# Kernel tuning notes

Hardware: AMD Instinct MI355X
Metric: run time of the kernel (lower is better)

Reference implementation:

```python
"""Bidirectional hybrid encoder trunk: interleaved mLSTM / multi-scale pooling token mixers with squared-ReLU MLP channel mixers.

Layer i uses token mixer (i mod 2): 0 = bidirectional mLSTM matrix memory (chunkwise-parallel, stabilised),
1 = multi-scale centred pooling mixer (PoolFormer style). Every layer: x += mixer(RMSNorm(x)); x += MLP(RMSNorm(x)).
A final RMSNorm is applied.

Inputs:  x (BATCH, SEQ, D_MODEL) float32 plus the parameters built in setup_inputs().
Output:  (BATCH, SEQ, D_MODEL).
"""
import jax, jax.numpy as jnp
from jax import lax
import numpy as np

D_MODEL = 1024
BATCH = 8
SEQ = 2048
DEPTH = 2

N_MIXERS = 2
N_MLSTM_LAYERS = (DEPTH + 1) // 2
N_POOL_LAYERS = DEPTH // 2
MLSTM_HEADS = 8
MLSTM_DV = D_MODEL // MLSTM_HEADS
MLSTM_DQK = MLSTM_DV // 2
MLSTM_CHUNK = 64
GATE_SOFTCAP = 15.0
MLSTM_IN_COLS = 2 * MLSTM_HEADS * MLSTM_DQK + 2 * MLSTM_HEADS * MLSTM_DV + 4 * MLSTM_HEADS
POOL_WINDOWS = (2, 4, 8, 16)
POOL_GROUPS = len(POOL_WINDOWS)
POOL_GROUP_DIM = D_MODEL // POOL_GROUPS
D_FF = 4 * D_MODEL
EPS = 1e-6


def _rmsnorm(x, g):
    xf = x.astype(jnp.float32)
    y = xf * lax.rsqrt(jnp.mean(xf * xf, axis=-1, keepdims=True) + EPS)
    return (y * g.astype(jnp.float32)).astype(x.dtype)


def _mlstm_chunkwise(q, k, v, log_i, log_f):
    """One-direction stabilised mLSTM in chunkwise-parallel form.
    q, k: (B,H,S,dk); v: (B,H,S,dv); log_i, log_f: (B,H,S). All float32.
    C_t = f_t C_{t-1} + i_t k_t v_t^T, n_t = f_t n_{t-1} + i_t k_t,
    h_t = (C_t^T q_t) / max(|n_t . q_t|, 1), with running-max stabiliser m.
    """
    B, H, S, dk = q.shape
    dv = v.shape[-1]
    L = MLSTM_CHUNK
    nc = S // L

    def to_chunks(t):
        return jnp.moveaxis(t.reshape((B, H, nc, L) + t.shape[3:]), 2, 0)

    xs = tuple(to_chunks(t) for t in (q, k, v, log_i, log_f))
    lower = jnp.tril(jnp.ones((L, L), dtype=bool))

    def step(carry, inp):
        C, n, m = carry
        qj, kj, vj, ij, fj = inp
        b = jnp.cumsum(fj, axis=-1)
        d = b[..., :, None] - b[..., None, :] + ij[..., None, :]
        d = jnp.where(lower, d, -jnp.inf)
        m_inter = b + m[..., None]
        m_t = jnp.maximum(m_inter, jnp.max(d, axis=-1))
        s = jnp.einsum('bhtd,bhsd->bhts', qj, kj) * jnp.exp(d - m_t[..., None])
        sc = jnp.exp(m_inter - m_t)
        num = jnp.einsum('bhts,bhsv->bhtv', s, vj) + sc[..., None] * jnp.einsum('bhtd,bhdv->bhtv', qj, C)
        den = jnp.sum(s, axis=-1) + sc * jnp.einsum('bhtd,bhd->bht', qj, n)
        h = num / jnp.maximum(jnp.abs(den), jnp.exp(-m_t))[..., None]
        b_last = b[..., -1]
        g = b_last[..., None] - b + ij
        m_new = jnp.maximum(b_last + m, jnp.max(g, axis=-1))
        decay = jnp.exp(b_last + m - m_new)
        wk = jnp.exp(g - m_new[..., None])
        C_new = decay[..., None, None] * C + jnp.einsum('bhs,bhsd,bhsv->bhdv', wk, kj, vj)
        n_new = decay[..., None] * n + jnp.einsum('bhs,bhsd->bhd', wk, kj)
        return (C_new, n_new, m_new), h

    init = (jnp.zeros((B, H, dk, dv), jnp.float32),
            jnp.zeros((B, H, dk), jnp.float32),
            jnp.zeros((B, H), jnp.float32))
    _, hc = lax.scan(step, init, xs)
    return jnp.moveaxis(hc, 0, 2).reshape(B, H, S, dv)


def _mlstm_mixer(u, w_in, gate_b, head_g, w_out):
    B, S, _ = u.shape
    H, dk, dv = MLSTM_HEADS, MLSTM_DQK, MLSTM_DV
    proj = u @ w_in
    cuts = [H * dk, 2 * H * dk, 2 * H * dk + H * dv, 2 * H * dk + 2 * H * dv]
    q, k, v, o, gates = jnp.split(proj, cuts, axis=-1)

    def heads(t, d):
        return t.reshape(B, S, H, d).transpose(0, 2, 1, 3).astype(jnp.float32)

    q = heads(q, dk) * (dk ** -0.5)
    k = heads(k, dk)
    v = heads(v, dv)
    g = gates.astype(jnp.float32) + gate_b.astype(jnp.float32)
    g = GATE_SOFTCAP * jnp.tanh(g / GATE_SOFTCAP)
    g = g.reshape(B, S, 4, H).transpose(2, 0, 3, 1)
    h_fwd = _mlstm_chunkwise(q, k, v, g[0], jax.nn.log_sigmoid(g[1]))

    def flip(t):
        return jnp.flip(t, axis=2)

    h_bwd = flip(_mlstm_chunkwise(flip(q), flip(k), flip(v), flip(g[2]), flip(jax.nn.log_sigmoid(g[3]))))
    h = h_fwd + h_bwd
    h = h * lax.rsqrt(jnp.mean(h * h, axis=-1, keepdims=True) + EPS)
    h = h.transpose(0, 2, 1, 3).reshape(B, S, H * dv) * head_g.astype(jnp.float32)
    h = (h * jax.nn.sigmoid(o.astype(jnp.float32))).astype(u.dtype)
    return h @ w_out


def _centred_mean(a, w):
    """Mean over positions [t - w//2, t + w - w//2) clipped to the sequence (valid-count average). a: (B,S,C)."""
    B, S, C = a.shape
    csum = jnp.concatenate([jnp.zeros((B, 1, C), jnp.float32),
                            jnp.cumsum(a.astype(jnp.float32), axis=1)], axis=1)
    t = np.arange(S)
    lo = np.clip(t - w // 2, 0, S)
    hi = np.clip(t + w - w // 2, 0, S)
    count = (hi - lo).astype(np.float32)
    return (csum[:, hi] - csum[:, lo]) / count[None, :, None]


def _pool_mixer(u, w_in, w_group, w_out, scale):
    B, S, _ = u.shape
    a = u @ w_in
    groups = jnp.split(a, POOL_GROUPS, axis=-1)
    pooled = jnp.stack([_centred_mean(gp, w) - gp.astype(jnp.float32)
                        for gp, w in zip(groups, POOL_WINDOWS)], axis=2)
    mixed = jnp.einsum('bsgc,gcd->bsgd', pooled.astype(u.dtype), w_group).reshape(B, S, D_MODEL)
    return (mixed @ w_out) * scale


def _mlp(u, w1, w2):
    return jnp.square(jax.nn.relu(u @ w1)) @ w2


def setup_inputs(seed: int = 0) -> dict:
    key = jax.random.key(seed)
    ks = jax.random.split(key, 16)
    D = D_MODEL

    def nrm(k, shape, fan_in):
        return jax.random.normal(k, shape, jnp.float32) * (fan_in ** -0.5)

    def gain(k, shape):
        return 1.0 + 0.02 * jax.random.normal(k, shape, jnp.float32)

    x = jax.random.normal(ks[0], (BATCH, SEQ, D), jnp.float32)
    mix_norm_g = gain(ks[1], (DEPTH, D))
    mlp_norm_g = gain(ks[2], (DEPTH, D))
    mlstm_w_in = nrm(ks[3], (N_MLSTM_LAYERS, D, MLSTM_IN_COLS), D)
    f_base = jnp.linspace(3.0, 6.0, MLSTM_HEADS, dtype=jnp.float32)
    zero = jnp.zeros_like(f_base)
    base = jnp.stack([zero, f_base, zero, f_base])[None]
    mlstm_gate_b = (base + 0.1 * jax.random.normal(ks[4], (N_MLSTM_LAYERS, 4, MLSTM_HEADS), jnp.float32)
                    ).reshape(N_MLSTM_LAYERS, 4 * MLSTM_HEADS)
    mlstm_head_g = gain(ks[5], (N_MLSTM_LAYERS, MLSTM_HEADS * MLSTM_DV))
    mlstm_w_out = nrm(ks[6], (N_MLSTM_LAYERS, MLSTM_HEADS * MLSTM_DV, D), MLSTM_HEADS * MLSTM_DV)
    pool_w_in = nrm(ks[7], (N_POOL_LAYERS, D, D), D)
    pool_w_group = nrm(ks[8], (N_POOL_LAYERS, POOL_GROUPS, POOL_GROUP_DIM, POOL_GROUP_DIM), POOL_GROUP_DIM)
    pool_w_out = nrm(ks[9], (N_POOL_LAYERS, D, D), D)
    pool_scale = gain(ks[10], (N_POOL_LAYERS, D))
    mlp_w1 = nrm(ks[11], (DEPTH, D, D_FF), D)
    mlp_w2 = nrm(ks[12], (DEPTH, D_FF, D), D_FF)
    final_norm_g = gain(ks[13], (D,))
    return {'x': x, 'mix_norm_g': mix_norm_g, 'mlp_norm_g': mlp_norm_g,
            'mlstm_w_in': mlstm_w_in, 'mlstm_gate_b': mlstm_gate_b, 'mlstm_head_g': mlstm_head_g,
            'mlstm_w_out': mlstm_w_out, 'pool_w_in': pool_w_in, 'pool_w_group': pool_w_group,
            'pool_w_out': pool_w_out, 'pool_scale': pool_scale, 'mlp_w1': mlp_w1, 'mlp_w2': mlp_w2,
            'final_norm_g': final_norm_g}


def reference(x, mix_norm_g, mlp_norm_g, mlstm_w_in, mlstm_gate_b, mlstm_head_g, mlstm_w_out,
              pool_w_in, pool_w_group, pool_w_out, pool_scale, mlp_w1, mlp_w2, final_norm_g):
    for i in range(DEPTH):
        j = i // N_MIXERS
        u = _rmsnorm(x, mix_norm_g[i])
        if i % N_MIXERS == 0:
            x = x + _mlstm_mixer(u, mlstm_w_in[j], mlstm_gate_b[j], mlstm_head_g[j], mlstm_w_out[j])
        else:
            x = x + _pool_mixer(u, pool_w_in[j], pool_w_group[j], pool_w_out[j], pool_scale[j])
        u = _rmsnorm(x, mlp_norm_g[i])
        x = x + _mlp(u, mlp_w1[i], mlp_w2[i])
    return _rmsnorm(x, final_norm_g)
```

## Files before the change

### kernel.hip

```cpp
#include <hip/hip_runtime.h>
#include <hip/hip_cooperative_groups.h>
#include <cstdio>
#include <cstdint>
namespace cg = cooperative_groups;
#ifndef EXP
#define EXP 0
#endif

#define LAS __attribute__((address_space(3)))
typedef unsigned short bf16_t;
typedef short bf16x8 __attribute__((ext_vector_type(8)));
typedef float f32x4 __attribute__((ext_vector_type(4)));
typedef unsigned u32x4 __attribute__((ext_vector_type(4)));
typedef unsigned u32x2 __attribute__((ext_vector_type(2)));

constexpr int D = 1024, BATCH = 8, SEQ = 2048, M = BATCH * SEQ, NH = 8, DK = 64, DV = 128, FF = 4096;
constexpr int NIN = 3104, NQKVO = 3072;
constexpr float EPS = 1e-6f, SOFTCAP = 15.0f;

constexpr size_t MiB = 1u << 20;
constexpr size_t WS_WIN = 2 * MiB, WS_WO = 9 * MiB, WS_PIN = 11 * MiB, WS_WG = 13 * MiB, WS_PO = 14 * MiB;
constexpr size_t WS_W1 = 16 * MiB  , WS_W2 = 32 * MiB  ;
constexpr size_t WS_U = 48 * MiB;
constexpr size_t WS_BIG = 80 * MiB;
constexpr size_t WS_QKVO = WS_BIG;
constexpr size_t WS_G = WS_BIG + 96 * MiB;
constexpr size_t WS_HB = WS_BIG + 98 * MiB;
constexpr size_t WS_H1 = WS_BIG;
constexpr size_t WS_PA = WS_BIG, WS_PL = WS_BIG + 32 * MiB, WS_MX = WS_BIG + 64 * MiB;
constexpr size_t WS_END = WS_BIG + 162 * MiB;

__device__ __forceinline__ unsigned cvt_pk_bf16(float lo, float hi) { unsigned r; asm("v_cvt_pk_bf16_f32 %0, %1, %2" : "=v"(r) : "v"(lo), "v"(hi)); return r; }
__device__ __forceinline__ float bf_lo(unsigned u) { return __uint_as_float(u << 16); }
__device__ __forceinline__ float bf_hi(unsigned u) { return __uint_as_float(u & 0xffff0000u); }

namespace pg8 {
constexpr int BM = 256, BK = 64, HALF = 128, HTB = HALF * BK * 2, STAGE_BYTES = 8 * HTB, NXCD = 8, WGM = 8;
__host__ __device__ __forceinline__ int lds_byte(int r, int c) { const int st = (r >> 4) * 2 + (c >> 5), rr = r & 15, cc = c & 31, ob = rr * 64 + cc * 2; return st * 1024 + (ob ^ (((ob >> 9) & 1) << 5)); }
__host__ __device__ __forceinline__ void stage_rc(int b, int& R, int& C) { const int st = b / 1024, sb = b % 1024, swz = sb ^ (((sb >> 9) & 1) << 5); R = (st >> 1) * 16 + swz / 64; C = (st & 1) * 32 + (swz % 64) / 2; }
__host__ __device__ __forceinline__ int perm32(int rho) { const int n = rho >> 4, i = rho & 15; return 8 * (i >> 2) + 4 * n + (i & 3); }

struct Unit { int pm, pn; };
struct Gemm { const bf16_t* A; const bf16_t* Bt; int M, N, K, lda, ldb, acol; };

struct StaticOrder {
    int nM, nN, nwg, G, c;
    __host__ __device__ void init(int M_, int N_, int G_, int c_) { nM = M_ / BM; nN = N_ / BM; nwg = nM * nN; G = G_; c = c_; }
    __host__ __device__ bool next(int i, Unit& u) const {
        const long L = (long)i * G + c; if (L >= nwg) return false;
        int wgid = (int)L; { const int q = nwg / NXCD, r = nwg % NXCD, xcd = wgid % NXCD, off = wgid / NXCD; wgid = (xcd < r ? xcd * (q + 1) : r * (q + 1) + (xcd - r) * q) + off; }
        const int nig = WGM * nN, gid = wgid / nig, fm = gid * WGM, gsz = (nM - fm) < WGM ? (nM - fm) : WGM;
        u.pm = fm + ((wgid % nig) % gsz); u.pn = (wgid % nig) / gsz; return true;
    }
};

template <int ACT  > struct EpiBf16 {
    static constexpr bool PERM = true;
    bf16_t* O; int ldc; int qtiles; float qscale;
    __device__ __forceinline__ void operator()(const f32x4 (&acc)[2][2][4][2], const Unit& u, int wr, int wc, int fr, int fq) const {
        const int row0 = u.pm * BM + wr * 64 + fr; const int col0 = u.pn * BM + wc * 32 + 8 * fq;
        const float sc = (u.pn < qtiles) ? qscale : 1.f;
#pragma unroll
        for (int ai = 0; ai < 2; ++ai)
#pragma unroll
            for (int m = 0; m < 4; ++m) { bf16_t* rowp = O + (size_t)(row0 + ai * HALF + m * 16) * ldc + col0;
#pragma unroll
                for (int bj = 0; bj < 2; ++bj) { f32x4 v0 = acc[ai][bj][m][0], v1 = acc[ai][bj][m][1];
                    if (ACT == 2) {
#pragma unroll
                        for (int e = 0; e < 4; ++e) { float a = fmaxf(v0[e], 0.f); v0[e] = a * a; float b = fmaxf(v1[e], 0.f); v1[e] = b * b; } }
                    v0 = v0 * sc; v1 = v1 * sc; u32x4 w; w.x = cvt_pk_bf16(v0[0], v0[1]); w.y = cvt_pk_bf16(v0[2], v0[3]); w.z = cvt_pk_bf16(v1[0], v1[1]); w.w = cvt_pk_bf16(v1[2], v1[3]);
                    *(u32x4*)(rowp + bj * HALF) = w; } }
    }
};
struct EpiResF32 {
    static constexpr bool PERM = false;
    const float* base; float* out; int ldc; const float* cscale;
    __device__ __forceinline__ void operator()(const f32x4 (&acc)[2][2][4][2], const Unit& u, int wr, int wc, int fr, int fq) const {
        const int col0 = u.pn * BM + wc * 32 + 4 * fq;
        f32x4 cs[2][2];
#pragma unroll
        for (int bj = 0; bj < 2; ++bj)
#pragma unroll
            for (int n = 0; n < 2; ++n) cs[bj][n] = cscale ? *(const f32x4*)(cscale + col0 + bj * HALF + n * 16) : (f32x4){1.f, 1.f, 1.f, 1.f};
#pragma unroll
        for (int ai = 0; ai < 2; ++ai)
#pragma unroll
            for (int m = 0; m < 4; ++m) { const size_t off = (size_t)(u.pm * BM + ai * HALF + wr * 64 + m * 16 + fr) * ldc + col0;
#pragma unroll
                for (int bj = 0; bj < 2; ++bj)
#pragma unroll
                    for (int n = 0; n < 2; ++n) { const f32x4 bs = *(const f32x4*)(base + off + bj * HALF + n * 16); *(f32x4*)(out + off + bj * HALF + n * 16) = bs + acc[ai][bj][m][n] * cs[bj][n]; } }
    }
};

template <class Epi>
__device__ __forceinline__ void gemm_phase(LAS unsigned char* lds, const Gemm g, const StaticOrder& S, const Epi& E) {
    int tid_ = threadIdx.x; asm volatile("" : "+v"(tid_));
    const int tid = tid_, wid = __builtin_amdgcn_readfirstlane(tid >> 6), lane = tid & 63, wr = wid >> 2, wc = wid & 3, fr = lane & 15, fq = lane >> 4;
    const int nt = g.K / BK;
    unsigned voffA[2], voffB[2];
#pragma unroll
    for (int i = 0; i < 2; ++i) { int R, C; stage_rc(tid * 16 + i * 8192, R, C); const int Rb = Epi::PERM ? ((R & ~31) + perm32(R & 31)) : R;
        voffA[i] = (unsigned)(R * g.lda + C) * 2u; voffB[i] = (unsigned)(Rb * g.ldb + C) * 2u; }
    const size_t kstep = (size_t)(BK * 2);
    const size_t hstepA = (size_t)HALF * g.lda * 2, hstepB = (size_t)HALF * g.ldb * 2;
    const size_t tstepA = 2 * hstepA, tstepB = 2 * hstepB;
// ... 96 lines not shown
    return b;
}
__device__ __forceinline__ void xcd_barrier_complete(unsigned* bar, unsigned x, unsigned& nloc, unsigned& nx) {
    const unsigned G = gridDim.x * gridDim.y * gridDim.z;
    unsigned sum, cnt, mine, sp = 0u;
    for (;;) {
        sum = 0u; cnt = 0u; mine = 0u;
#pragma unroll
        for (unsigned j = 0; j < 16; ++j) { const unsigned c = xb_ld(&bar[XB_XCNT(j)]); sum += c; cnt += (c > 0u) ? 1u : 0u; mine = (j == x) ? c : mine; }
        if (sum == G) break;
        __builtin_amdgcn_s_sleep(1);
        if ((++sp & 255u) == 0u) { if (xb_ld(&bar[XB_TMO])) break; if (sp > XB_SPIN_CAP) { atomicAdd(&bar[XB_TMO], 1u); break; } }
    }
    nloc = mine > 0u ? mine : 1u; nx = cnt > 0u ? cnt : 1u;
}
__device__ __forceinline__ void xcd_barrier(unsigned* const bbar, const unsigned bx, volatile LAS unsigned* const bst) {
    asm volatile("s_waitcnt vmcnt(0)" ::: "memory");
    __syncthreads();
    if (threadIdx.x == 0) {
        unsigned* bar = bbar;
        __builtin_amdgcn_s_waitcnt(0);
        unsigned nloc = bst[0], nx = bst[1];
        if (nloc == 0u) { xcd_barrier_complete(bar, bx, nloc, nx); bst[0] = nloc; bst[1] = nx; }
        const unsigned old = xb_add(&bar[XB_XSUB(bx)], 1u);
        const unsigned gen = old / nloc;
        if (old + 1u == (gen + 1u) * nloc) {
            __builtin_amdgcn_fence(__ATOMIC_RELEASE, "agent");
            asm volatile("s_waitcnt vmcnt(0)" ::: "memory");
            const unsigned og = xb_add(&bar[XB_TOP], 1u);
            const unsigned tg = og / nx;
            if (og + 1u == (tg + 1u) * nx) xb_add(&bar[XB_TOPGEN], 1u);
            else XB_SPIN(xb_ld(&bar[XB_TOPGEN]) == tg, bar);
            __builtin_amdgcn_fence(__ATOMIC_ACQUIRE, "agent");
            xb_add(&bar[XB_XGEN(bx)], 1u);
            asm volatile("s_waitcnt vmcnt(0)" ::: "memory");
// ... 10 lines not shown
#pragma unroll
    for (int o = 1; o < 64; o <<= 1) v += __shfl_xor(v, o);
    return v;
}
__device__ __forceinline__ float wave_incl_sum(float v, int lane) {
#pragma unroll
    for (int o = 1; o < 64; o <<= 1) { const float t = __shfl_up(v, o); if (lane >= o) v += t; }
    return v;
}
__device__ __forceinline__ float wave_incl_max(float v, int lane) {
#pragma unroll
    for (int o = 1; o < 64; o <<= 1) { const float t = __shfl_up(v, o); if (lane >= o) v = fmaxf(v, t); }
    return v;
}

__device__ __forceinline__ void transpose_item(const float* W, int K, int N, bf16_t* WT, LAS float* scr, int item, int lane) {
    const int nblk = N / 32, kb = item / nblk, nb = item % nblk, k0 = 64 * kb, n0 = 32 * nb;
#pragma unroll 8
    for (int i = 0; i < 32; ++i) { const int kk = 2 * i + (lane >> 5); scr[kk * 33 + (lane & 31)] = W[(size_t)(k0 + kk) * N + n0 + (lane & 31)]; }
    asm volatile("s_waitcnt lgkmcnt(0)" ::: "memory");
    const int c = lane & 7;
#pragma unroll
    for (int j = 0; j < 4; ++j) { const int n = (lane >> 3) + 8 * j; const LAS float* s = scr + (8 * c) * 33 + n;
        u32x4 o; o.x = cvt_pk_bf16(s[0 * 33], s[1 * 33]); o.y = cvt_pk_bf16(s[2 * 33], s[3 * 33]); o.z = cvt_pk_bf16(s[4 * 33], s[5 * 33]); o.w = cvt_pk_bf16(s[6 * 33], s[7 * 33]);
        *(u32x4*)(WT + (size_t)(n0 + n) * K + k0 + 8 * c) = o; }
    asm volatile("s_waitcnt lgkmcnt(0)" ::: "memory");
}

__device__ __forceinline__ void rms_row_bf16(const float* xrow, const float* g, bf16_t* orow, int lane) {
    const f32x4* xr = (const f32x4*)xrow + lane; const f32x4* gr = (const f32x4*)g + lane;
    f32x4 v[4]; float s = 0.f;
#pragma unroll
    for (int j = 0; j < 4; ++j) { v[j] = xr[64 * j]; s += (v[j].x * v[j].x + v[j].y * v[j].y) + (v[j].z * v[j].z + v[j].w * v[j].w); }
    const float r = 1.0f / sqrtf(wave_sum(s) * (1.f / D) + EPS);
    u32x2* o8 = (u32x2*)orow + lane;
#pragma unroll
    for (int j = 0; j < 4; ++j) { const f32x4 gg = gr[64 * j]; u32x2 w; w.x = cvt_pk_bf16(v[j].x * r * gg.x, v[j].y * r * gg.y); w.y = cvt_pk_bf16(v[j].z * r * gg.z, v[j].w * r * gg.w); o8[64 * j] = w; }
}
__device__ __forceinline__ void rms_row_f32(const float* xrow, const float* g, float* orow, int lane) {
    const f32x4* xr = (const f32x4*)xrow + lane; const f32x4* gr = (const f32x4*)g + lane;
    f32x4 v[4]; float s = 0.f;
#pragma unroll
    for (int j = 0; j < 4; ++j) { v[j] = xr[64 * j]; s += (v[j].x * v[j].x + v[j].y * v[j].y) + (v[j].z * v[j].z + v[j].w * v[j].w); }
    const float r = 1.0f / sqrtf(wave_sum(s) * (1.f / D) + EPS);
    f32x4* o = (f32x4*)orow + lane;
#pragma unroll
    for (int j = 0; j < 4; ++j) { const f32x4 gg = gr[64 * j]; o[64 * j] = v[j] * r * gg; }
}

constexpr int LS = 72;
constexpr int ML_Q = 0, ML_K = 9216, ML_KWT = 18432, ML_VT = 27648, ML_CT = 39168, ML_END = 50688;

__device__ __forceinline__ void mlstm_phase(LAS unsigned char* lds, const bf16_t* QKVO, const float* Gt, float* HF, float* HB, int tid, int lane, int wave) {
    const int fr = lane & 15, fq = lane >> 4, tt = wave & 3, vs = wave >> 2;
    LAS bf16_t* Qs = (LAS bf16_t*)(lds + ML_Q); LAS bf16_t* Ks = (LAS bf16_t*)(lds + ML_K); LAS bf16_t* KwT = (LAS bf16_t*)(lds + ML_KWT);
    LAS bf16_t* VT = (LAS bf16_t*)(lds + ML_VT); LAS bf16_t* CT = (LAS bf16_t*)(lds + ML_CT);
    for (int item = blockIdx.x; item < 256; item += gridDim.x) {
        const int vh = item & 1, dir = (item >> 1) & 1, h = (item >> 2) & 7, b = item >> 5;
        const bf16_t* qb = QKVO + (size_t)b * SEQ * NQKVO + h * DK + 8 * wave;
        const bf16_t* kb = qb + 512;
        const bf16_t* vb = QKVO + (size_t)b * SEQ * NQKVO + 1024 + h * DV + vh * 64 + 8 * wave;
        const float* gi = Gt + (size_t)b * SEQ * 32 + (2 * dir) * 8 + h; const float* gf = gi + 8;
// ... 111 lines not shown
struct Params {
    const float* x; const float* mix_g; const float* mlp_g; const float* w_in; const float* gate_b; const float* head_g; const float* w_out;
    const float* pw_in; const float* pw_group; const float* pw_out; const float* p_scale; const float* w1; const float* w2; const float* fin_g;
    float* out; unsigned char* ws;
};
constexpr int LDS_BYTES = 147456;

__global__ void __launch_bounds__(512, 2) fwd_kernel(Params p) {
    extern __shared__ __attribute__((aligned(16))) unsigned char lds_raw[];
    LAS unsigned char* lds = (LAS unsigned char*)lds_raw;
    cg::grid_group grid = cg::this_grid();
    if (p.ws == nullptr) grid.sync();
    volatile LAS unsigned* MISC = (volatile LAS unsigned*)(lds + 131072 + 320);
    if (threadIdx.x < 32) MISC[threadIdx.x] = 0u;
    __syncthreads();
    unsigned* const xb_bar = (unsigned*)p.ws + 4096; const unsigned xb_x = xb_xcc_id();
    if (threadIdx.x == 0) (void)xb_add(&xb_bar[XB_XCNT(xb_x)], 1u);
#if EXP == 2
#define GSYNC() do { xcd_barrier(xb_bar, xb_x, MISC + 8); xcd_barrier(xb_bar, xb_x, MISC + 8); } while (0)
#else
#define GSYNC() xcd_barrier(xb_bar, xb_x, MISC + 8)
#endif
    const int G = gridDim.x, NGW = G * 8;
#define LANE_INIT int tid = threadIdx.x; asm volatile("" : "+v"(tid)); const int lane = tid & 63, wave = __builtin_amdgcn_readfirstlane(tid >> 6), gw = blockIdx.x * 8 + wave; (void)gw; (void)lane;
    unsigned char* ws = p.ws;
    bf16_t* WinT = (bf16_t*)(ws + WS_WIN); bf16_t* WoT = (bf16_t*)(ws + WS_WO); bf16_t* PinT = (bf16_t*)(ws + WS_PIN); bf16_t* WgT = (bf16_t*)(ws + WS_WG); bf16_t* PoT = (bf16_t*)(ws + WS_PO);
    bf16_t* W1T = (bf16_t*)(ws + WS_W1); bf16_t* W2T = (bf16_t*)(ws + WS_W2);
    bf16_t* U = (bf16_t*)(ws + WS_U); bf16_t* QKVO = (bf16_t*)(ws + WS_QKVO); float* Gt = (float*)(ws + WS_G); float* HB = (float*)(ws + WS_HB); float* HF = p.out;
    bf16_t* H1 = (bf16_t*)(ws + WS_H1); bf16_t* PA = (bf16_t*)(ws + WS_PA); bf16_t* PL = (bf16_t*)(ws + WS_PL); bf16_t* MX = (bf16_t*)(ws + WS_MX);
    float* XR = p.out;

    {
        LANE_INIT
        LAS float* scr = (LAS float*)(lds + wave * 16384);
        constexpr int I_IN = (D / 64) * (NIN / 32), I_SQ = (D / 64) * (D / 32), I_G = (256 / 64) * (256 / 32), I_1 = (D / 64) * (FF / 32), I_2 = (FF / 64) * (D / 32);
        constexpr int NITEMS = I_IN + 3 * I_SQ + 4 * I_G + 2 * I_1 + 2 * I_2;
        for (int it = gw; it < NITEMS; it += NGW) {
            int r = it;
            if (r < I_IN) { transpose_item(p.w_in, D, NIN, WinT, scr, r, lane); continue; } r -= I_IN;
            if (r < I_SQ) { transpose_item(p.w_out, D, D, WoT, scr, r, lane); continue; } r -= I_SQ;
            if (r < I_SQ) { transpose_item(p.pw_in, D, D, PinT, scr, r, lane); continue; } r -= I_SQ;
            if (r < I_SQ) { transpose_item(p.pw_out, D, D, PoT, scr, r, lane); continue; } r -= I_SQ;
            if (r < 4 * I_G) { const int g = r / I_G; transpose_item(p.pw_group + (size_t)g * 65536, 256, 256, WgT + (size_t)g * 65536, scr, r % I_G, lane); continue; } r -= 4 * I_G;
            if (r < 2 * I_1) { const int l = r / I_1; transpose_item(p.w1 + (size_t)l * D * FF, D, FF, W1T + (size_t)l * D * FF, scr, r % I_1, lane); continue; } r -= 2 * I_1;
            { const int l = r / I_2; transpose_item(p.w2 + (size_t)l * D * FF, FF, D, W2T + (size_t)l * D * FF, scr, r % I_2, lane); }
        }
        for (int mrow = gw; mrow < M; mrow += NGW) rms_row_bf16(p.x + (size_t)mrow * D, p.mix_g, U + (size_t)mrow * D, lane);
    }
    GSYNC();

    {
        pg8::Gemm g{U, WinT, M, NQKVO, D, D, D, 0}; pg8::StaticOrder S; S.init(M, NQKVO, G, (int)blockIdx.x);
        pg8::EpiBf16<0> E{QKVO, NQKVO, 2, 0.125f};
        pg8::gemm_phase(lds, g, S, E);
        LANE_INIT
        const int fr = lane & 15, fq = lane >> 4;
        for (int job = gw; job < M / 16; job += NGW) {
            const int tok0 = job * 16;
            const bf16_t* ap0 = WinT + (size_t)(NQKVO + fr) * D + 8 * fq; const bf16_t* ap1 = ap0 + 16 * D; const bf16_t* bp = U + (size_t)(tok0 + fr) * D + 8 * fq;
            f32x4 acc0 = (f32x4){0.f, 0.f, 0.f, 0.f}, acc1 = (f32x4){0.f, 0.f, 0.f, 0.f};
#pragma unroll 4
            for (int ks = 0; ks < D / 32; ++ks) {
                const bf16x8 a0 = *(const bf16x8*)(ap0 + 32 * ks), a1 = *(const bf16x8*)(ap1 + 32 * ks), bb = *(const bf16x8*)(bp + 32 * ks);
                acc0 = __builtin_amdgcn_mfma_f32_16x16x32_bf16(a0, bb, acc0, 0, 0, 0);
                acc1 = __builtin_amdgcn_mfma_f32_16x16x32_bf16(a1, bb, acc1, 0, 0, 0);
            }
#pragma unroll
            for (int nt = 0; nt < 2; ++nt) {
                const int n0 = 16 * nt + 4 * fq; const f32x4 bias = *(const f32x4*)(p.gate_b + n0);
                f32x4 gv = (nt ? acc1 : acc0) + bias;
                const bool isf = ((n0 >> 3) & 1) != 0;
#pragma unroll
                for (int e = 0; e < 4; ++e) { float t = SOFTCAP * tanhf(gv[e] * (1.0f / SOFTCAP)); if (isf) t = fminf(t, 0.f) - log1pf(expf(-fabsf(t))); gv[e] = t; }
                *(f32x4*)(Gt + (size_t)(tok0 + fr) * 32 + n0) = gv;
            }
        }
    }
    GSYNC();

    { LANE_INIT mlstm_phase(lds, QKVO, Gt, HF, HB, tid, lane, wave); }
#if EXP == 1
    GSYNC(); { LANE_INIT mlstm_phase(lds, QKVO, Gt, HF, HB, tid, lane, wave); }
#endif
    GSYNC();

    { LANE_INIT
    for (int row = gw; row < M; row += NGW) {
#pragma unroll
        for (int jj = 0; jj < 4; ++jj) {
            const int c = 4 * lane + 256 * jj;
            const f32x4 hf = *(const f32x4*)(HF + (size_t)row * D + c), hb = *(const f32x4*)(HB + (size_t)row * D + c);
            const f32x4 hh = hf + hb;
            float ss = (hh.x * hh.x + hh.y * hh.y) + (hh.z * hh.z + hh.w * hh.w);
#pragma unroll
            for (int o = 1; o < 32; o <<= 1) ss += __shfl_xor(ss, o);
            const float r = 1.0f / sqrtf(ss * (1.f / DV) + EPS);
            const u32x2 ov = *(const u32x2*)(QKVO + (size_t)row * NQKVO + 2048 + c);
            const f32x4 hg = *(const f32x4*)(p.head_g + c);
            const float o0 = bf_lo(ov.x), o1 = bf_hi(ov.x), o2 = bf_lo(ov.y), o3 = bf_hi(ov.y);
            const float y0 = hh.x * r * hg.x / (1.f + __expf(-o0)), y1 = hh.y * r * hg.y / (1.f + __expf(-o1));
            const float y2 = hh.z * r * hg.z / (1.f + __expf(-o2)), y3 = hh.w * r * hg.w / (1.f + __expf(-o3));
            u32x2 w; w.x = cvt_pk_bf16(y0, y1); w.y = cvt_pk_bf16(y2, y3);
            *(u32x2*)(U + (size_t)row * D + c) = w;
        }
    } }
    GSYNC();

    {
        pg8::Gemm g{U, WoT, M, D, D, D, D, 0}; pg8::StaticOrder S; S.init(M, D, G, (int)blockIdx.x);
        pg8::EpiResF32 E{p.x, XR, D, nullptr};
        pg8::gemm_phase(lds, g, S, E);
    }
    GSYNC();

    for (int layer = 0; layer < 2; ++layer) {
        if (layer == 1) {
            { LANE_INIT for (int mrow = gw; mrow < M; mrow += NGW) rms_row_bf16(XR + (size_t)mrow * D, p.mix_g + D, U + (size_t)mrow * D, lane); }
            GSYNC();
            {
                pg8::Gemm g{U, PinT, M, D, D, D, D, 0}; pg8::StaticOrder S; S.init(M, D, G, (int)blockIdx.x);
                pg8::EpiBf16<0> E{PA, D, 0, 1.f};
                pg8::gemm_phase(lds, g, S, E);
            }
            GSYNC();
            { LANE_INIT
            for (int task = blockIdx.x * 512 + tid; task < M * 128; task += G * 512) {
                const int row = task >> 7, cgp = task & 127, gidx = cgp >> 5, w = 2 << gidx, t = row & (SEQ - 1), rb = row - t;
                const int lo = max(t - (w >> 1), 0), hi = min(t + w - (w >> 1), SEQ);
                float s[8];
#pragma unroll
                for (int e = 0; e < 8; ++e) s[e] = 0.f;
                for (int r = lo; r < hi; ++r) {
                    const u32x4 v = *(const u32x4*)(PA + (size_t)(rb + r) * D + 8 * cgp);
                    s[0] += bf_lo(v.x); s[1] += bf_hi(v.x); s[2] += bf_lo(v.y); s[3] += bf_hi(v.y); s[4] += bf_lo(v.z); s[5] += bf_hi(v.z); s[6] += bf_lo(v.w); s[7] += bf_hi(v.w);
                }
                const float ic = 1.0f / (float)(hi - lo);
                const u32x4 v = *(const u32x4*)(PA + (size_t)row * D + 8 * cgp);
                u32x4 o;
                o.x = cvt_pk_bf16(s[0] * ic - bf_lo(v.x), s[1] * ic - bf_hi(v.x)); o.y = cvt_pk_bf16(s[2] * ic - bf_lo(v.y), s[3] * ic - bf_hi(v.y));
                o.z = cvt_pk_bf16(s[4] * ic - bf_lo(v.z), s[5] * ic - bf_hi(v.z)); o.w = cvt_pk_bf16(s[6] * ic - bf_lo(v.w), s[7] * ic - bf_hi(v.w));
                *(u32x4*)(PL + (size_t)row * D + 8 * cgp) = o;
            } }
            GSYNC();
            {
                pg8::Gemm g{PL, WgT, M, D, 256, D, 256, 256}; pg8::StaticOrder S; S.init(M, D, G, (int)blockIdx.x);
                pg8::EpiBf16<0> E{MX, D, 0, 1.f};
                pg8::gemm_phase(lds, g, S, E);
            }
            GSYNC();
            {
                pg8::Gemm g{MX, PoT, M, D, D, D, D, 0}; pg8::StaticOrder S; S.init(M, D, G, (int)blockIdx.x);
                pg8::EpiResF32 E{XR, XR, D, p.p_scale};
                pg8::gemm_phase(lds, g, S, E);
            }
            GSYNC();
        }
        { LANE_INIT for (int mrow = gw; mrow < M; mrow += NGW) rms_row_bf16(XR + (size_t)mrow * D, p.mlp_g + (size_t)layer * D, U + (size_t)mrow * D, lane); }
        GSYNC();
        {
            pg8::Gemm g{U, W1T + (size_t)layer * D * FF, M, FF, D, D, D, 0}; pg8::StaticOrder S; S.init(M, FF, G, (int)blockIdx.x);
            pg8::EpiBf16<2> E{H1, FF, 0, 1.f};
            pg8::gemm_phase(lds, g, S, E);
        }
        GSYNC();
        {
            pg8::Gemm g{H1, W2T + (size_t)layer * D * FF, M, D, FF, FF, FF, 0}; pg8::StaticOrder S; S.init(M, D, G, (int)blockIdx.x);
            pg8::EpiResF32 E{XR, XR, D, nullptr};
            pg8::gemm_phase(lds, g, S, E);
        }
        GSYNC();
    }
    { LANE_INIT for (int mrow = gw; mrow < M; mrow += NGW) rms_row_f32(XR + (size_t)mrow * D, p.fin_g, p.out + (size_t)mrow * D, lane); }
}

extern "C" void kernel_launch(void* const* d_in, const int* in_sizes, int n_in, void* d_out, int out_size, void* d_ws, size_t ws_size, hipStream_t stream) {
    static int grid_blocks = 0;
    if (grid_blocks == 0) {
        int dev = 0, cus = 0, per_cu = 0;
        hipGetDevice(&dev);
        hipDeviceGetAttribute(&cus, hipDeviceAttributeMultiprocessorCount, dev);
        hipFuncSetAttribute((const void*)fwd_kernel, hipFuncAttributeMaxDynamicSharedMemorySize, LDS_BYTES);
        hipOccupancyMaxActiveBlocksPerMultiprocessor(&per_cu, (const void*)fwd_kernel, 512, LDS_BYTES);
        if (per_cu < 1) per_cu = 1;
        if (per_cu > 1) per_cu = 1;
        grid_blocks = cus * per_cu;
        if (ws_size < WS_END) { fprintf(stderr, "kernel_launch: workspace too small (%zu < %zu)\n", ws_size, (size_t)WS_END); grid_blocks = -1; }
    }
// ... 12 lines not shown
```

Baseline: 1.169 ms.

## Fold RMSNorm into GEMM epilogues and fuse pooling group and output weights

Folds each RMSNorm gain into the transposed weights and applies the per-row inverse RMS in the GEMM epilogue. The row sums of squares are accumulated atomically in the residual epilogue, which also writes a bf16 copy of the residual stream, so the separate normalization passes go away. The pooling mixer's group weight and output weight are premultiplied into a single matrix, which removes one full GEMM and its intermediate buffer. Pooling itself becomes a register-resident sliding-window sum, and the gate projection splits K across waves with an LDS reduction. The cost is extra atomics, bf16 rounding of the normalized inputs and the premultiplied weight, and a larger workspace.

```diff
diff --git a/kernel.hip b/kernel.hip
--- a/kernel.hip
+++ b/kernel.hip
@@ -28,7 +28,12 @@
 constexpr size_t WS_HB = WS_BIG + 98 * MiB;
 constexpr size_t WS_H1 = WS_BIG;
 constexpr size_t WS_PA = WS_BIG, WS_PL = WS_BIG + 32 * MiB, WS_MX = WS_BIG + 64 * MiB;
-constexpr size_t WS_END = WS_BIG + 162 * MiB;
+constexpr size_t WS_XB = WS_BIG + 128 * MiB;
+constexpr size_t WS_WC = WS_PIN - 0;
+constexpr size_t WS_WGB = WS_WG;
+constexpr size_t WS_WCT = 242 * MiB;
+constexpr size_t WS_SS = 65536;
+constexpr size_t WS_END = 244 * MiB;
 
 __device__ __forceinline__ unsigned cvt_pk_bf16(float lo, float hi) { unsigned r; asm("v_cvt_pk_bf16_f32 %0, %1, %2" : "=v"(r) : "v"(lo), "v"(hi)); return r; }
 __device__ __forceinline__ float bf_lo(unsigned u) { return __uint_as_float(u << 16); }
@@ -57,25 +62,28 @@
 template <int ACT  > struct EpiBf16 {
     static constexpr bool PERM = true;
     bf16_t* O; int ldc; int qtiles; float qscale;
+    const float* ss;
     __device__ __forceinline__ void operator()(const f32x4 (&acc)[2][2][4][2], const Unit& u, int wr, int wc, int fr, int fq) const {
         const int row0 = u.pm * BM + wr * 64 + fr; const int col0 = u.pn * BM + wc * 32 + 8 * fq;
-        const float sc = (u.pn < qtiles) ? qscale : 1.f;
+        const float sc0 = (u.pn < qtiles) ? qscale : 1.f;
 #pragma unroll
         for (int ai = 0; ai < 2; ++ai)
 #pragma unroll
             for (int m = 0; m < 4; ++m) { bf16_t* rowp = O + (size_t)(row0 + ai * HALF + m * 16) * ldc + col0;
-#pragma unroll
-                for (int bj = 0; bj < 2; ++bj) { f32x4 v0 = acc[ai][bj][m][0], v1 = acc[ai][bj][m][1];
+                const float sc = ss ? sc0 / sqrtf(ss[row0 + ai * HALF + m * 16] * (1.f / 1024.f) + 1e-6f) : sc0;
+#pragma unroll
+                for (int bj = 0; bj < 2; ++bj) { f32x4 v0 = acc[ai][bj][m][0] * sc, v1 = acc[ai][bj][m][1] * sc;
                     if (ACT == 2) {
 #pragma unroll
                         for (int e = 0; e < 4; ++e) { float a = fmaxf(v0[e], 0.f); v0[e] = a * a; float b = fmaxf(v1[e], 0.f); v1[e] = b * b; } }
-                    v0 = v0 * sc; v1 = v1 * sc; u32x4 w; w.x = cvt_pk_bf16(v0[0], v0[1]); w.y = cvt_pk_bf16(v0[2], v0[3]); w.z = cvt_pk_bf16(v1[0], v1[1]); w.w = cvt_pk_bf16(v1[2], v1[3]);
+                    u32x4 w; w.x = cvt_pk_bf16(v0[0], v0[1]); w.y = cvt_pk_bf16(v0[2], v0[3]); w.z = cvt_pk_bf16(v1[0], v1[1]); w.w = cvt_pk_bf16(v1[2], v1[3]);
                     *(u32x4*)(rowp + bj * HALF) = w; } }
     }
 };
 struct EpiResF32 {
     static constexpr bool PERM = false;
     const float* base; float* out; int ldc; const float* cscale;
+    bf16_t* xb; float* ss;
     __device__ __forceinline__ void operator()(const f32x4 (&acc)[2][2][4][2], const Unit& u, int wr, int wc, int fr, int fq) const {
         const int col0 = u.pn * BM + wc * 32 + 4 * fq;
         f32x4 cs[2][2];
@@ -86,11 +94,16 @@
 #pragma unroll
         for (int ai = 0; ai < 2; ++ai)
 #pragma unroll
-            for (int m = 0; m < 4; ++m) { const size_t off = (size_t)(u.pm * BM + ai * HALF + wr * 64 + m * 16 + fr) * ldc + col0;
+            for (int m = 0; m < 4; ++m) { const size_t off = (size_t)(u.pm * BM + ai * HALF + wr * 64 + m * 16 + fr) * ldc + col0; float q = 0.f;
 #pragma unroll
                 for (int bj = 0; bj < 2; ++bj)
 #pragma unroll
-                    for (int n = 0; n < 2; ++n) { const f32x4 bs = *(const f32x4*)(base + off + bj * HALF + n * 16); *(f32x4*)(out + off + bj * HALF + n * 16) = bs + acc[ai][bj][m][n] * cs[bj][n]; } }
+                    for (int n = 0; n < 2; ++n) { const f32x4 bs = *(const f32x4*)(base + off + bj * HALF + n * 16); const f32x4 o = bs + acc[ai][bj][m][n] * cs[bj][n];
+                        *(f32x4*)(out + off + bj * HALF + n * 16) = o;
+                        if (xb) { u32x2 w; w.x = cvt_pk_bf16(o[0], o[1]); w.y = cvt_pk_bf16(o[2], o[3]); *(u32x2*)(xb + off + bj * HALF + n * 16) = w; }
+                        q += (o[0] * o[0] + o[1] * o[1]) + (o[2] * o[2] + o[3] * o[3]); }
+                if (ss) { q += __shfl_xor(q, 16); q += __shfl_xor(q, 32);
+                    if (fq == 0) (void)__hip_atomic_fetch_add(ss + (u.pm * BM + ai * HALF + wr * 64 + m * 16 + fr), q, __ATOMIC_RELAXED, __HIP_MEMORY_SCOPE_AGENT); } }
     }
 };
 
@@ -217,11 +230,11 @@
     }
     nloc = mine > 0u ? mine : 1u; nx = cnt > 0u ? cnt : 1u;
 }
-__device__ __forceinline__ void xcd_barrier(unsigned* const bbar, const unsigned bx, volatile LAS unsigned* const bst) {
+__device__ __forceinline__ void xcd_barrier(unsigned* const bbar, volatile LAS unsigned* const bst) {
     asm volatile("s_waitcnt vmcnt(0)" ::: "memory");
     __syncthreads();
     if (threadIdx.x == 0) {
-        unsigned* bar = bbar;
+        unsigned* bar = bbar; const unsigned bx = xb_xcc_id();
         __builtin_amdgcn_s_waitcnt(0);
         unsigned nloc = bst[0], nx = bst[1];
         if (nloc == 0u) { xcd_barrier_complete(bar, bx, nloc, nx); bst[0] = nloc; bst[1] = nx; }
@@ -262,10 +275,10 @@
     return v;
 }
 
-__device__ __forceinline__ void transpose_item(const float* W, int K, int N, bf16_t* WT, LAS float* scr, int item, int lane) {
+__device__ __forceinline__ void transpose_item(const float* W, int K, int N, bf16_t* WT, LAS float* scr, int item, int lane, const float* kgain = nullptr) {
     const int nblk = N / 32, kb = item / nblk, nb = item % nblk, k0 = 64 * kb, n0 = 32 * nb;
-#pragma unroll 8
-    for (int i = 0; i < 32; ++i) { const int kk = 2 * i + (lane >> 5); scr[kk * 33 + (lane & 31)] = W[(size_t)(k0 + kk) * N + n0 + (lane & 31)]; }
+#pragma unroll
+    for (int i = 0; i < 32; ++i) { const int kk = 2 * i + (lane >> 5); const float gk = kgain ? kgain[k0 + kk] : 1.f; scr[kk * 33 + (lane & 31)] = W[(size_t)(k0 + kk) * N + n0 + (lane & 31)] * gk; }
     asm volatile("s_waitcnt lgkmcnt(0)" ::: "memory");
     const int c = lane & 7;
 #pragma unroll
@@ -294,6 +307,33 @@
     f32x4* o = (f32x4*)orow + lane;
 #pragma unroll
     for (int j = 0; j < 4; ++j) { const f32x4 gg = gr[64 * j]; o[64 * j] = v[j] * r * gg; }
+}
+
+
+template <int W, int T> __device__ __forceinline__ void pool_run(const bf16_t* src, bf16_t* dst, int t0) {
+    constexpr int H = W / 2, NR = T + W - 1;
+    u32x4 r[NR];
+    const bf16_t* p0 = src + ((long)t0 - H) * D;
+#pragma unroll
+    for (int k = 0; k < NR; ++k) r[k] = *(const u32x4*)(p0 + (size_t)k * D);
+#pragma unroll
+    for (int k = 0; k < NR; ++k) { const int t = t0 - H + k; if (k < H || k >= T + H) { const bool ok = (t >= 0) && (t < SEQ); r[k] = ok ? r[k] : (u32x4){0u, 0u, 0u, 0u}; } }
+    float s[8];
+#pragma unroll
+    for (int e = 0; e < 8; ++e) s[e] = 0.f;
+#pragma unroll
+    for (int k = 0; k < W; ++k) { s[0] += bf_lo(r[k].x); s[1] += bf_hi(r[k].x); s[2] += bf_lo(r[k].y); s[3] += bf_hi(r[k].y); s[4] += bf_lo(r[k].z); s[5] += bf_hi(r[k].z); s[6] += bf_lo(r[k].w); s[7] += bf_hi(r[k].w); }
+#pragma unroll
+    for (int i = 0; i < T; ++i) {
+        const int t = t0 + i; const int lo = max(t - H, 0), hi = min(t + H, SEQ); const float ic = 1.0f / (float)(hi - lo);
+        const u32x4 v = r[i + H]; u32x4 o;
+        o.x = cvt_pk_bf16(s[0] * ic - bf_lo(v.x), s[1] * ic - bf_hi(v.x)); o.y = cvt_pk_bf16(s[2] * ic - bf_lo(v.y), s[3] * ic - bf_hi(v.y));
+        o.z = cvt_pk_bf16(s[4] * ic - bf_lo(v.z), s[5] * ic - bf_hi(v.z)); o.w = cvt_pk_bf16(s[6] * ic - bf_lo(v.w), s[7] * ic - bf_hi(v.w));
+        *(u32x4*)(dst + (size_t)t * D) = o;
+        if (i + 1 < T) { const u32x4 a = r[i + W], d = r[i];
+            s[0] += bf_lo(a.x) - bf_lo(d.x); s[1] += bf_hi(a.x) - bf_hi(d.x); s[2] += bf_lo(a.y) - bf_lo(d.y); s[3] += bf_hi(a.y) - bf_hi(d.y);
+            s[4] += bf_lo(a.z) - bf_lo(d.z); s[5] += bf_hi(a.z) - bf_hi(d.z); s[6] += bf_lo(a.w) - bf_lo(d.w); s[7] += bf_hi(a.w) - bf_hi(d.w); }
+    }
 }
 
 constexpr int LS = 72;
@@ -435,66 +475,89 @@
     volatile LAS unsigned* MISC = (volatile LAS unsigned*)(lds + 131072 + 320);
     if (threadIdx.x < 32) MISC[threadIdx.x] = 0u;
     __syncthreads();
-    unsigned* const xb_bar = (unsigned*)p.ws + 4096; const unsigned xb_x = xb_xcc_id();
-    if (threadIdx.x == 0) (void)xb_add(&xb_bar[XB_XCNT(xb_x)], 1u);
+    if (threadIdx.x == 0) (void)xb_add((unsigned*)p.ws + 4096 + XB_XCNT(xb_xcc_id()), 1u);
 #if EXP == 2
-#define GSYNC() do { xcd_barrier(xb_bar, xb_x, MISC + 8); xcd_barrier(xb_bar, xb_x, MISC + 8); } while (0)
+#define GSYNC() do { xcd_barrier((unsigned*)p.ws + 4096, MISC + 8); xcd_barrier((unsigned*)p.ws + 4096, MISC + 8); } while (0)
 #else
-#define GSYNC() xcd_barrier(xb_bar, xb_x, MISC + 8)
+#define GSYNC() xcd_barrier((unsigned*)p.ws + 4096, MISC + 8)
 #endif
     const int G = gridDim.x, NGW = G * 8;
 #define LANE_INIT int tid = threadIdx.x; asm volatile("" : "+v"(tid)); const int lane = tid & 63, wave = __builtin_amdgcn_readfirstlane(tid >> 6), gw = blockIdx.x * 8 + wave; (void)gw; (void)lane;
     unsigned char* ws = p.ws;
-    bf16_t* WinT = (bf16_t*)(ws + WS_WIN); bf16_t* WoT = (bf16_t*)(ws + WS_WO); bf16_t* PinT = (bf16_t*)(ws + WS_PIN); bf16_t* WgT = (bf16_t*)(ws + WS_WG); bf16_t* PoT = (bf16_t*)(ws + WS_PO);
-    bf16_t* W1T = (bf16_t*)(ws + WS_W1); bf16_t* W2T = (bf16_t*)(ws + WS_W2);
-    bf16_t* U = (bf16_t*)(ws + WS_U); bf16_t* QKVO = (bf16_t*)(ws + WS_QKVO); float* Gt = (float*)(ws + WS_G); float* HB = (float*)(ws + WS_HB); float* HF = p.out;
-    bf16_t* H1 = (bf16_t*)(ws + WS_H1); bf16_t* PA = (bf16_t*)(ws + WS_PA); bf16_t* PL = (bf16_t*)(ws + WS_PL); bf16_t* MX = (bf16_t*)(ws + WS_MX);
+    bf16_t* WinT = (bf16_t*)(ws + WS_WIN); bf16_t* WoT = (bf16_t*)(ws + WS_WO); bf16_t* PinT = (bf16_t*)(ws + WS_PIN); bf16_t* WgB = (bf16_t*)(ws + WS_WGB); bf16_t* PoT = (bf16_t*)(ws + WS_PO);
+    bf16_t* WcT = (bf16_t*)(ws + WS_WCT); bf16_t* W1T = (bf16_t*)(ws + WS_W1); bf16_t* W2T = (bf16_t*)(ws + WS_W2);
+    bf16_t* U = (bf16_t*)(ws + WS_U); bf16_t* XB = (bf16_t*)(ws + WS_XB); bf16_t* QKVO = (bf16_t*)(ws + WS_QKVO); float* Gt = (float*)(ws + WS_G); float* HB = (float*)(ws + WS_HB); float* HF = p.out;
+    bf16_t* H1 = (bf16_t*)(ws + WS_H1); bf16_t* PA = (bf16_t*)(ws + WS_PA); bf16_t* PL = (bf16_t*)(ws + WS_PL);
+    float* SS = (float*)(ws + WS_SS);
     float* XR = p.out;
 
-    {
+    for (int rep = 0; rep < (EXP == 4 ? 2 : 1); ++rep) {
         LANE_INIT
         LAS float* scr = (LAS float*)(lds + wave * 16384);
-        constexpr int I_IN = (D / 64) * (NIN / 32), I_SQ = (D / 64) * (D / 32), I_G = (256 / 64) * (256 / 32), I_1 = (D / 64) * (FF / 32), I_2 = (FF / 64) * (D / 32);
-        constexpr int NITEMS = I_IN + 3 * I_SQ + 4 * I_G + 2 * I_1 + 2 * I_2;
+        constexpr int I_IN = (D / 64) * (NIN / 32), I_SQ = (D / 64) * (D / 32), I_1 = (D / 64) * (FF / 32), I_2 = (FF / 64) * (D / 32);
+        constexpr int NITEMS = I_IN + 3 * I_SQ + 2 * I_1 + 2 * I_2;
         for (int it = gw; it < NITEMS; it += NGW) {
             int r = it;
-            if (r < I_IN) { transpose_item(p.w_in, D, NIN, WinT, scr, r, lane); continue; } r -= I_IN;
+            if (r < I_IN) { transpose_item(p.w_in, D, NIN, WinT, scr, r, lane, p.mix_g); continue; } r -= I_IN;
             if (r < I_SQ) { transpose_item(p.w_out, D, D, WoT, scr, r, lane); continue; } r -= I_SQ;
-            if (r < I_SQ) { transpose_item(p.pw_in, D, D, PinT, scr, r, lane); continue; } r -= I_SQ;
+            if (r < I_SQ) { transpose_item(p.pw_in, D, D, PinT, scr, r, lane, p.mix_g + D); continue; } r -= I_SQ;
             if (r < I_SQ) { transpose_item(p.pw_out, D, D, PoT, scr, r, lane); continue; } r -= I_SQ;
-            if (r < 4 * I_G) { const int g = r / I_G; transpose_item(p.pw_group + (size_t)g * 65536, 256, 256, WgT + (size_t)g * 65536, scr, r % I_G, lane); continue; } r -= 4 * I_G;
-            if (r < 2 * I_1) { const int l = r / I_1; transpose_item(p.w1 + (size_t)l * D * FF, D, FF, W1T + (size_t)l * D * FF, scr, r % I_1, lane); continue; } r -= 2 * I_1;
+            if (r < 2 * I_1) { const int l = r / I_1; transpose_item(p.w1 + (size_t)l * D * FF, D, FF, W1T + (size_t)l * D * FF, scr, r % I_1, lane, p.mlp_g + (size_t)l * D); continue; } r -= 2 * I_1;
             { const int l = r / I_2; transpose_item(p.w2 + (size_t)l * D * FF, FF, D, W2T + (size_t)l * D * FF, scr, r % I_2, lane); }
         }
-        for (int mrow = gw; mrow < M; mrow += NGW) rms_row_bf16(p.x + (size_t)mrow * D, p.mix_g, U + (size_t)mrow * D, lane);
+        for (int i = blockIdx.x * 512 + tid; i < 4 * 256 * 256 / 4; i += G * 512) {
+            const f32x4 v = *((const f32x4*)p.pw_group + i); u32x2 w; w.x = cvt_pk_bf16(v.x, v.y); w.y = cvt_pk_bf16(v.z, v.w); *((u32x2*)WgB + i) = w; }
+        for (int i = blockIdx.x * 512 + tid; i < 4 * M; i += G * 512) SS[M + i] = 0.f;
+        for (int mrow = 2 * gw; mrow < M; mrow += 2 * NGW) {
+            const f32x4* xr = (const f32x4*)(p.x + (size_t)mrow * D) + lane; u32x2* o8 = (u32x2*)(U + (size_t)mrow * D) + lane; float sq0 = 0.f, sq1 = 0.f;
+            f32x4 v[8];
+#pragma unroll
+            for (int j = 0; j < 8; ++j) v[j] = xr[64 * j];
+#pragma unroll
+            for (int j = 0; j < 8; ++j) { const float q = (v[j].x * v[j].x + v[j].y * v[j].y) + (v[j].z * v[j].z + v[j].w * v[j].w); if (j < 4) sq0 += q; else sq1 += q;
+                u32x2 w; w.x = cvt_pk_bf16(v[j].x, v[j].y); w.y = cvt_pk_bf16(v[j].z, v[j].w); o8[64 * j] = w; }
+            sq0 = wave_sum(sq0); sq1 = wave_sum(sq1); if (lane == 0) { SS[mrow] = sq0; SS[mrow + 1] = sq1; }
+        }
     }
     GSYNC();
 
     {
-        pg8::Gemm g{U, WinT, M, NQKVO, D, D, D, 0}; pg8::StaticOrder S; S.init(M, NQKVO, G, (int)blockIdx.x);
-        pg8::EpiBf16<0> E{QKVO, NQKVO, 2, 0.125f};
-        pg8::gemm_phase(lds, g, S, E);
+        { pg8::Gemm g{U, WinT, M, NQKVO, D, D, D, 0}; pg8::StaticOrder S; S.init(M, NQKVO, G, (int)blockIdx.x);
+          pg8::EpiBf16<0> E{QKVO, NQKVO, 2, 0.125f, SS};
+          pg8::gemm_phase(lds, g, S, E); }
+        { pg8::Gemm g{PoT, WgB, D, D, 256, D, 256, 256}; pg8::StaticOrder S; S.init(D, D, G, (int)(G - 1 - blockIdx.x));
+          pg8::EpiBf16<0> E{WcT, D, 0, 1.f, nullptr};
+          pg8::gemm_phase(lds, g, S, E); }
         LANE_INIT
-        const int fr = lane & 15, fq = lane >> 4;
-        for (int job = gw; job < M / 16; job += NGW) {
-            const int tok0 = job * 16;
-            const bf16_t* ap0 = WinT + (size_t)(NQKVO + fr) * D + 8 * fq; const bf16_t* ap1 = ap0 + 16 * D; const bf16_t* bp = U + (size_t)(tok0 + fr) * D + 8 * fq;
+        const int fr = lane & 15, fq = lane >> 4, kh = wave >> 2;
+        for (int rep = 0; rep < (EXP == 8 ? 2 : 1); ++rep)
+        for (int jb = blockIdx.x; jb < M / 64; jb += G) {
+            const int tok0 = jb * 64 + (wave & 3) * 16;
+            const bf16_t* ap0 = WinT + (size_t)(NQKVO + fr) * D + 8 * fq + kh * 512; const bf16_t* ap1 = ap0 + 16 * D; const bf16_t* bp = U + (size_t)(tok0 + fr) * D + 8 * fq + kh * 512;
             f32x4 acc0 = (f32x4){0.f, 0.f, 0.f, 0.f}, acc1 = (f32x4){0.f, 0.f, 0.f, 0.f};
-#pragma unroll 4
-            for (int ks = 0; ks < D / 32; ++ks) {
+#pragma unroll 8
+            for (int ks = 0; ks < 16; ++ks) {
                 const bf16x8 a0 = *(const bf16x8*)(ap0 + 32 * ks), a1 = *(const bf16x8*)(ap1 + 32 * ks), bb = *(const bf16x8*)(bp + 32 * ks);
                 acc0 = __builtin_amdgcn_mfma_f32_16x16x32_bf16(a0, bb, acc0, 0, 0, 0);
                 acc1 = __builtin_amdgcn_mfma_f32_16x16x32_bf16(a1, bb, acc1, 0, 0, 0);
             }
-#pragma unroll
-            for (int nt = 0; nt < 2; ++nt) {
-                const int n0 = 16 * nt + 4 * fq; const f32x4 bias = *(const f32x4*)(p.gate_b + n0);
-                f32x4 gv = (nt ? acc1 : acc0) + bias;
-                const bool isf = ((n0 >> 3) & 1) != 0;
-#pragma unroll
-                for (int e = 0; e < 4; ++e) { float t = SOFTCAP * tanhf(gv[e] * (1.0f / SOFTCAP)); if (isf) t = fminf(t, 0.f) - log1pf(expf(-fabsf(t))); gv[e] = t; }
-                *(f32x4*)(Gt + (size_t)(tok0 + fr) * 32 + n0) = gv;
-            }
+            LAS f32x4* red = (LAS f32x4*)lds + ((wave & 3) * 64 + lane) * 2;
+            if (kh == 1) { red[0] = acc0; red[1] = acc1; }
+            __syncthreads();
+            if (kh == 0) {
+                acc0 += red[0]; acc1 += red[1];
+                const float rr = 1.0f / sqrtf(SS[tok0 + fr] * (1.f / D) + EPS);
+#pragma unroll
+                for (int nt = 0; nt < 2; ++nt) {
+                    const int n0 = 16 * nt + 4 * fq; const f32x4 bias = *(const f32x4*)(p.gate_b + n0);
+                    f32x4 gv = (nt ? acc1 : acc0) * rr + bias;
+                    const bool isf = ((n0 >> 3) & 1) != 0;
+#pragma unroll
+                    for (int e = 0; e < 4; ++e) { float t = SOFTCAP * tanhf(gv[e] * (1.0f / SOFTCAP)); if (isf) t = fminf(t, 0.f) - log1pf(expf(-fabsf(t))); gv[e] = t; }
+                    *(f32x4*)(Gt + (size_t)(tok0 + fr) * 32 + n0) = gv;
+                }
+            }
+            __syncthreads();
         }
     }
     GSYNC();
@@ -506,6 +569,7 @@
     GSYNC();
 
     { LANE_INIT
+    for (int rep = 0; rep < (EXP == 6 ? 2 : 1); ++rep)
     for (int row = gw; row < M; row += NGW) {
 #pragma unroll
         for (int jj = 0; jj < 4; ++jj) {
@@ -529,69 +593,68 @@
 
     {
         pg8::Gemm g{U, WoT, M, D, D, D, D, 0}; pg8::StaticOrder S; S.init(M, D, G, (int)blockIdx.x);
-        pg8::EpiResF32 E{p.x, XR, D, nullptr};
+        pg8::EpiResF32 E{p.x, XR, D, nullptr, XB, SS + M};
         pg8::gemm_phase(lds, g, S, E);
+#if EXP == 3
+        pg8::EpiResF32 E2{p.x, (float*)(ws + WS_BIG), D, nullptr, (bf16_t*)(ws + WS_BIG + 64 * MiB), SS + 5 * M};
+        pg8::gemm_phase(lds, g, S, E2);
+#endif
     }
     GSYNC();
 
+#define PHASE_PTRS unsigned char* wsp = p.ws; asm volatile("" : "+s"(wsp)); float* XRp = p.out; asm volatile("" : "+s"(XRp)); float* SSp = (float*)(wsp + WS_SS); (void)SSp; (void)XRp;
     for (int layer = 0; layer < 2; ++layer) {
         if (layer == 1) {
-            { LANE_INIT for (int mrow = gw; mrow < M; mrow += NGW) rms_row_bf16(XR + (size_t)mrow * D, p.mix_g + D, U + (size_t)mrow * D, lane); }
+            {
+                PHASE_PTRS
+                pg8::Gemm g{(bf16_t*)(wsp + WS_XB), (bf16_t*)(wsp + WS_PIN), M, D, D, D, D, 0}; pg8::StaticOrder S; S.init(M, D, G, (int)blockIdx.x);
+                pg8::EpiBf16<0> E{(bf16_t*)(wsp + WS_PA), D, 0, 1.f, SSp + 2 * M};
+                pg8::gemm_phase(lds, g, S, E);
+            }
             GSYNC();
-            {
-                pg8::Gemm g{U, PinT, M, D, D, D, D, 0}; pg8::StaticOrder S; S.init(M, D, G, (int)blockIdx.x);
-                pg8::EpiBf16<0> E{PA, D, 0, 1.f};
-                pg8::gemm_phase(lds, g, S, E);
-            }
-            GSYNC();
-            { LANE_INIT
-            for (int task = blockIdx.x * 512 + tid; task < M * 128; task += G * 512) {
-                const int row = task >> 7, cgp = task & 127, gidx = cgp >> 5, w = 2 << gidx, t = row & (SEQ - 1), rb = row - t;
-                const int lo = max(t - (w >> 1), 0), hi = min(t + w - (w >> 1), SEQ);
-                float s[8];
-#pragma unroll
-                for (int e = 0; e < 8; ++e) s[e] = 0.f;
-                for (int r = lo; r < hi; ++r) {
-                    const u32x4 v = *(const u32x4*)(PA + (size_t)(rb + r) * D + 8 * cgp);
-                    s[0] += bf_lo(v.x); s[1] += bf_hi(v.x); s[2] += bf_lo(v.y); s[3] += bf_hi(v.y); s[4] += bf_lo(v.z); s[5] += bf_hi(v.z); s[6] += bf_lo(v.w); s[7] += bf_hi(v.w);
-                }
-                const float ic = 1.0f / (float)(hi - lo);
-                const u32x4 v = *(const u32x4*)(PA + (size_t)row * D + 8 * cgp);
-                u32x4 o;
-                o.x = cvt_pk_bf16(s[0] * ic - bf_lo(v.x), s[1] * ic - bf_hi(v.x)); o.y = cvt_pk_bf16(s[2] * ic - bf_lo(v.y), s[3] * ic - bf_hi(v.y));
-                o.z = cvt_pk_bf16(s[4] * ic - bf_lo(v.z), s[5] * ic - bf_hi(v.z)); o.w = cvt_pk_bf16(s[6] * ic - bf_lo(v.w), s[7] * ic - bf_hi(v.w));
-                *(u32x4*)(PL + (size_t)row * D + 8 * cgp) = o;
+            { LANE_INIT PHASE_PTRS
+            for (int rep = 0; rep < (EXP == 7 ? 2 : 1); ++rep)
+            for (int wt = gw; wt < 2048; wt += NGW) {
+                const int rp = wt & 63, gidx = (wt >> 6) & 3, b = wt >> 8;
+                const int t0 = (2 * rp + (lane >> 5)) * 16;
+                const bf16_t* src = (const bf16_t*)(wsp + WS_PA) + (size_t)b * SEQ * D + gidx * 256 + 8 * (lane & 31);
+                bf16_t* dst = (bf16_t*)(wsp + WS_PL) + (size_t)b * SEQ * D + gidx * 256 + 8 * (lane & 31);
+                if (gidx == 0) pool_run<2, 16>(src, dst, t0); else if (gidx == 1) pool_run<4, 16>(src, dst, t0); else if (gidx == 2) pool_run<8, 16>(src, dst, t0); else { pool_run<16, 8>(src, dst, t0); pool_run<16, 8>(src, dst, t0 + 8); }
             } }
             GSYNC();
             {
-                pg8::Gemm g{PL, WgT, M, D, 256, D, 256, 256}; pg8::StaticOrder S; S.init(M, D, G, (int)blockIdx.x);
-                pg8::EpiBf16<0> E{MX, D, 0, 1.f};
+                PHASE_PTRS
+                pg8::Gemm g{(bf16_t*)(wsp + WS_PL), (bf16_t*)(wsp + WS_WCT), M, D, D, D, D, 0}; pg8::StaticOrder S; S.init(M, D, G, (int)blockIdx.x);
+                pg8::EpiResF32 E{XRp, XRp, D, p.p_scale, (bf16_t*)(wsp + WS_XB), SSp + 3 * M};
                 pg8::gemm_phase(lds, g, S, E);
             }
             GSYNC();
-            {
-                pg8::Gemm g{MX, PoT, M, D, D, D, D, 0}; pg8::StaticOrder S; S.init(M, D, G, (int)blockIdx.x);
-                pg8::EpiResF32 E{XR, XR, D, p.p_scale};
-                pg8::gemm_phase(lds, g, S, E);
-            }
-            GSYNC();
-        }
-        { LANE_INIT for (int mrow = gw; mrow < M; mrow += NGW) rms_row_bf16(XR + (size_t)mrow * D, p.mlp_g + (size_t)layer * D, U + (size_t)mrow * D, lane); }
+        }
+        {
+            PHASE_PTRS
+            pg8::Gemm g{(bf16_t*)(wsp + WS_XB), (bf16_t*)(wsp + WS_W1) + (size_t)layer * D * FF, M, FF, D, D, D, 0}; pg8::StaticOrder S; S.init(M, FF, G, (int)blockIdx.x);
+            pg8::EpiBf16<2> E{(bf16_t*)(wsp + WS_H1), FF, 0, 1.f, SSp + (size_t)(layer ? 3 : 1) * M};
+            pg8::gemm_phase(lds, g, S, E);
+#if EXP == 5
+            pg8::gemm_phase(lds, g, S, E);
+#endif
+        }
         GSYNC();
         {
-            pg8::Gemm g{U, W1T + (size_t)layer * D * FF, M, FF, D, D, D, 0}; pg8::StaticOrder S; S.init(M, FF, G, (int)blockIdx.x);
-            pg8::EpiBf16<2> E{H1, FF, 0, 1.f};
+            PHASE_PTRS
+            pg8::Gemm g{(bf16_t*)(wsp + WS_H1), (bf16_t*)(wsp + WS_W2) + (size_t)layer * D * FF, M, D, FF, FF, FF, 0}; pg8::StaticOrder S; S.init(M, D, G, (int)blockIdx.x);
+            pg8::EpiResF32 E{XRp, XRp, D, nullptr, layer ? nullptr : (bf16_t*)(wsp + WS_XB), SSp + (size_t)(layer ? 4 : 2) * M};
             pg8::gemm_phase(lds, g, S, E);
         }
         GSYNC();
-        {
-            pg8::Gemm g{H1, W2T + (size_t)layer * D * FF, M, D, FF, FF, FF, 0}; pg8::StaticOrder S; S.init(M, D, G, (int)blockIdx.x);
-            pg8::EpiResF32 E{XR, XR, D, nullptr};
-            pg8::gemm_phase(lds, g, S, E);
-        }
-        GSYNC();
-    }
-    { LANE_INIT for (int mrow = gw; mrow < M; mrow += NGW) rms_row_f32(XR + (size_t)mrow * D, p.fin_g, p.out + (size_t)mrow * D, lane); }
+    }
+    { LANE_INIT
+      for (int mrow = gw; mrow < M; mrow += NGW) {
+          const float r = 1.0f / sqrtf(SS[4 * M + mrow] * (1.f / D) + EPS);
+          f32x4* xr = (f32x4*)(p.out + (size_t)mrow * D) + lane; const f32x4* gr = (const f32x4*)p.fin_g + lane;
+#pragma unroll
+          for (int j = 0; j < 4; ++j) xr[64 * j] = xr[64 * j] * r * gr[64 * j];
+      } }
 }
 
 extern "C" void kernel_launch(void* const* d_in, const int* in_sizes, int n_in, void* d_out, int out_size, void* d_ws, size_t ws_size, hipStream_t stream) {
```

Result: faster. 1.096 ms (-6.2%).
